# Kernel tuning notes

Measured on AMD Instinct MI355X. Metric: run time of the kernel, lower is better.

Reference implementation:

```python
"""Hybrid autoregressive decoder trunk of DEPTH post-norm (DeepNorm) layers.
Even layers: one combined input projection whose columns are split into
  [retention q | k | v | gate | pooling input]; mixer A = chunkwise multi-scale
  retention (4 heads), mixer B = causal multi-scale pooling (4 channel groups,
  windows 2/4/8/16); outputs concatenated -> one output projection.
Odd layers: mixer C = sliding-window (128) grouped-query attention with learned
  per-head sinks and ALiBi distance penalties, computed in banded 128-blocks.
Every layer: x <- LN(alpha*x + mixer(x)); x <- LN(alpha*x + ConvGLU-FFN(x)).
Input x: (BATCH, SEQ, D_MODEL) float32. Output: (BATCH, SEQ, D_MODEL).
"""
import jax
import jax.numpy as jnp
from jax import lax

D_MODEL = 2048
BATCH = 4
SEQ = 4096
DEPTH = 4

RET_HEAD_DIM = 256
RET_HEADS = (D_MODEL // 2) // RET_HEAD_DIM
RET_WIDTH = RET_HEADS * RET_HEAD_DIM
RET_CHUNK = 128
POOL_WINDOWS = (2, 4, 8, 16)
POOL_WIDTH = D_MODEL - RET_WIDTH
POOL_GROUP = POOL_WIDTH // len(POOL_WINDOWS)
EVEN_IN = 4 * RET_WIDTH + POOL_WIDTH
ATTN_HEAD_DIM = 64
ATTN_Q_HEADS = D_MODEL // ATTN_HEAD_DIM
ATTN_KV_HEADS = ATTN_Q_HEADS // 8
ATTN_GROUP = ATTN_Q_HEADS // ATTN_KV_HEADS
ATTN_Q_WIDTH = ATTN_Q_HEADS * ATTN_HEAD_DIM
ATTN_KV_WIDTH = ATTN_KV_HEADS * ATTN_HEAD_DIM
ODD_IN = ATTN_Q_WIDTH + 2 * ATTN_KV_WIDTH
WINDOW = 128
ATTN_BLOCK = 128
D_FF = 5632
CONV_WIDTH = 3
N_EVEN = (DEPTH + 1) // 2
N_ODD = DEPTH // 2
DEEPNORM_ALPHA = (2 * DEPTH) ** 0.25
DEEPNORM_BETA = (8 * DEPTH) ** -0.25
LN_EPS = 1e-5


def layer_norm(x, g, b):
    xf = x.astype(jnp.float32)
    mu = jnp.mean(xf, axis=-1, keepdims=True)
    var = jnp.mean(jnp.square(xf - mu), axis=-1, keepdims=True)
    return ((xf - mu) * lax.rsqrt(var + LN_EPS) * g + b).astype(x.dtype)


def head_norm(y):
    mu = jnp.mean(y, axis=-1, keepdims=True)
    var = jnp.mean(jnp.square(y - mu), axis=-1, keepdims=True)
    return (y - mu) * lax.rsqrt(var + LN_EPS)


def retention_chunkwise(q, k, v):
    B, S, H, dk = q.shape
    C = RET_CHUNK
    N = S // C
    log_gamma = jnp.log1p(-(2.0 ** (-5.0 - jnp.arange(H, dtype=jnp.float32))))
    qc = q.reshape(B, N, C, H, dk)
    kc = (k * dk ** -0.5).reshape(B, N, C, H, dk)
    vc = v.reshape(B, N, C, H, v.shape[-1])
    pos = jnp.arange(C, dtype=jnp.float32)
    diff = pos[:, None] - pos[None, :]
    decay_in = jnp.where(diff[None] >= 0,
                         jnp.exp(log_gamma[:, None, None] * jnp.maximum(diff, 0.0)[None]), 0.0)
    scores = jnp.einsum('bnihd,bnjhd->bnhij', qc, kc) * decay_in
    inner = jnp.einsum('bnhij,bnjhe->bnihe', scores, vc)
    zeta = jnp.exp(log_gamma[:, None] * (C - 1.0 - pos)[None, :])
    kv = jnp.einsum('bnjhd,hj,bnjhe->bnhde', kc, zeta, vc)
    chunk_decay = jnp.exp(log_gamma * C)[:, None, None]

    def step(state, kv_n):
        return state * chunk_decay + kv_n, state

    init = jnp.zeros((B, H, dk, vc.shape[-1]), jnp.float32)
    _, prev = lax.scan(step, init, jnp.moveaxis(kv, 1, 0))
    prev = jnp.moveaxis(prev, 0, 1)
    xi = jnp.exp(log_gamma[:, None] * (pos + 1.0)[None, :])
    cross = jnp.einsum('bnihd,bnhde,hi->bnihe', qc, prev, xi)
    return (inner + cross).reshape(B, S, H, vc.shape[-1])


def multiscale_pool(u, pool_w, pool_scale):
    B, S, _ = u.shape
    uf = u.astype(jnp.float32)
    cs = jnp.cumsum(uf, axis=1)
    t = jnp.arange(S)
    outs = []
    for gi, w in enumerate(POOL_WINDOWS):
        lo, hi = gi * POOL_GROUP, (gi + 1) * POOL_GROUP
        csg = cs[..., lo:hi]
        lagged = jnp.pad(csg, ((0, 0), (w, 0), (0, 0)))[:, :S]
        count = jnp.minimum(t + 1, w).astype(jnp.float32)[None, :, None]
        pooled = (csg - lagged) / count - uf[..., lo:hi]
        outs.append(pooled @ pool_w[gi].astype(jnp.float32))
    return (jnp.concatenate(outs, axis=-1) * pool_scale.astype(jnp.float32)).astype(u.dtype)


def retention_pool_mixer(x, w_in, pool_w, pool_scale, w_out):
    B, S, _ = x.shape
    h = x @ w_in
    q, k, v, g, u = jnp.split(h, [RET_WIDTH, 2 * RET_WIDTH, 3 * RET_WIDTH, 4 * RET_WIDTH], axis=-1)
    heads = lambda a: a.astype(jnp.float32).reshape(B, S, RET_HEADS, RET_HEAD_DIM)
    y = head_norm(retention_chunkwise(heads(q), heads(k), heads(v))).reshape(B, S, RET_WIDTH)
    y_ret = (jax.nn.silu(g.astype(jnp.float32)) * y).astype(x.dtype)
    y_pool = multiscale_pool(u, pool_w, pool_scale)
    return jnp.concatenate([y_ret, y_pool], axis=-1) @ w_out


def alibi_slopes(n):
    start = 2.0 ** (-8.0 / n)
    return start ** jnp.arange(1, n + 1, dtype=jnp.float32)


def with_prev_block(a):
    pad = [(0, 0), (1, 0)] + [(0, 0)] * (a.ndim - 2)
    prev = jnp.pad(a[:, :-1], pad)
    return jnp.concatenate([prev, a], axis=2)


def swa_sink_attention(x, w_qkv, b_qkv, sinks, w_out):
    B, S, _ = x.shape
    L = ATTN_BLOCK
    NB = S // L
    h = x @ w_qkv + b_qkv
    q, k, v = jnp.split(h, [ATTN_Q_WIDTH, ATTN_Q_WIDTH + ATTN_KV_WIDTH], axis=-1)
    q = q.reshape(B, NB, L, ATTN_KV_HEADS, ATTN_GROUP, ATTN_HEAD_DIM)
    kb = with_prev_block(k.reshape(B, NB, L, ATTN_KV_HEADS, ATTN_HEAD_DIM))
    vb = with_prev_block(v.reshape(B, NB, L, ATTN_KV_HEADS, ATTN_HEAD_DIM))
    scores = jnp.einsum('bnikgd,bnjkd->bnkgij', q, kb).astype(jnp.float32) * ATTN_HEAD_DIM ** -0.5
    i = jnp.arange(L)
    j = jnp.arange(2 * L)
    delta = L + i[:, None] - j[None, :]
    s_pos = jnp.arange(NB)[:, None] * L - L + j[None, :]
    valid = (delta >= 0)[None] & (delta < WINDOW)[None] & (s_pos >= 0)[:, None, :]
    slopes = alibi_slopes(ATTN_Q_HEADS).reshape(ATTN_KV_HEADS, ATTN_GROUP)
    bias = -slopes[:, :, None, None] * delta.astype(jnp.float32)
    scores = jnp.where(valid[None, :, None, None], scores + bias[None, None], -jnp.inf)
    sink = sinks.astype(jnp.float32).reshape(ATTN_KV_HEADS, ATTN_GROUP)[None, None, :, :, None, None]
    m = jnp.maximum(jnp.max(scores, axis=-1, keepdims=True), sink)
    p = jnp.exp(scores - m)
    probs = p / (jnp.sum(p, axis=-1, keepdims=True) + jnp.exp(sink - m))
    o = jnp.einsum('bnkgij,bnjkd->bnikgd', probs.astype(vb.dtype), vb)
    return o.reshape(B, S, ATTN_Q_WIDTH) @ w_out


def conv_glu_ffn(x, w_in, conv_w, conv_b, w_out):
    S = x.shape[1]
    h = x @ w_in
    hp = jnp.pad(h, ((0, 0), (CONV_WIDTH - 1, 0), (0, 0)))
    hc = conv_b + hp[:, 0:S] * conv_w[0]
    for kk in range(1, CONV_WIDTH):
        hc = hc + hp[:, kk:kk + S] * conv_w[kk]
    gate, val = jnp.split(hc, 2, axis=-1)
    return (jax.nn.gelu(gate, approximate=False) * val) @ w_out


def setup_inputs(seed: int = 0) -> dict:
    key = jax.random.key(seed)
    ks = jax.random.split(key, 16)

    def nrm(k, shape, scale):
        return jax.random.normal(k, shape, jnp.float32) * scale

    return {
        'x': nrm(ks[0], (BATCH, SEQ, D_MODEL), 1.0),
        'ln_gain': 1.0 + nrm(ks[1], (DEPTH, 2, D_MODEL), 0.02),
        'ln_bias': nrm(ks[2], (DEPTH, 2, D_MODEL), 0.02),
        'even_w_in': nrm(ks[3], (N_EVEN, D_MODEL, EVEN_IN), D_MODEL ** -0.5),
        'pool_w': nrm(ks[4], (N_EVEN, len(POOL_WINDOWS), POOL_GROUP, POOL_GROUP), POOL_GROUP ** -0.5),
        'pool_scale': 1.0 + nrm(ks[5], (N_EVEN, POOL_WIDTH), 0.1),
        'even_w_out': nrm(ks[6], (N_EVEN, D_MODEL, D_MODEL), DEEPNORM_BETA * D_MODEL ** -0.5),
        'attn_w_qkv': nrm(ks[7], (N_ODD, D_MODEL, ODD_IN), D_MODEL ** -0.5),
        'attn_b_qkv': nrm(ks[8], (N_ODD, ODD_IN), 0.02),
        'attn_sinks': nrm(ks[9], (N_ODD, ATTN_Q_HEADS), 0.5),
        'attn_w_out': nrm(ks[10], (N_ODD, ATTN_Q_WIDTH, D_MODEL), DEEPNORM_BETA * ATTN_Q_WIDTH ** -0.5),
        'ffn_w_in': nrm(ks[11], (DEPTH, D_MODEL, 2 * D_FF), D_MODEL ** -0.5),
        'ffn_conv_w': nrm(ks[12], (DEPTH, CONV_WIDTH, 2 * D_FF), CONV_WIDTH ** -0.5),
        'ffn_conv_b': nrm(ks[13], (DEPTH, 2 * D_FF), 0.02),
        'ffn_w_out': nrm(ks[14], (DEPTH, D_FF, D_MODEL), DEEPNORM_BETA * D_FF ** -0.5),
    }


def reference(x, ln_gain, ln_bias, even_w_in, pool_w, pool_scale, even_w_out,
              attn_w_qkv, attn_b_qkv, attn_sinks, attn_w_out,
              ffn_w_in, ffn_conv_w, ffn_conv_b, ffn_w_out):
    for layer in range(DEPTH):
        li = layer // 2
        if layer % 2 == 0:
            mix = retention_pool_mixer(x, even_w_in[li], pool_w[li], pool_scale[li], even_w_out[li])
        else:
            mix = swa_sink_attention(x, attn_w_qkv[li], attn_b_qkv[li], attn_sinks[li], attn_w_out[li])
        x = layer_norm(DEEPNORM_ALPHA * x + mix, ln_gain[layer, 0], ln_bias[layer, 0])
        ffn = conv_glu_ffn(x, ffn_w_in[layer], ffn_conv_w[layer], ffn_conv_b[layer], ffn_w_out[layer])
        x = layer_norm(DEEPNORM_ALPHA * x + ffn, ln_gain[layer, 1], ln_bias[layer, 1])
    return x
```

## Files before the change

### kernel.hip

```cpp
#include <hip/hip_runtime.h>
#include <hip/hip_cooperative_groups.h>
#include <cstdio>
#include <cstdint>
namespace cg = cooperative_groups;

#define LAS __attribute__((address_space(3)))
typedef unsigned short bf16_t;
typedef short bf16x8 __attribute__((ext_vector_type(8)));
typedef short s16x4 __attribute__((ext_vector_type(4)));
typedef float f32x4 __attribute__((ext_vector_type(4)));
typedef float f32x2 __attribute__((ext_vector_type(2)));
typedef unsigned u32x4 __attribute__((ext_vector_type(4)));
typedef unsigned u32x2 __attribute__((ext_vector_type(2)));
typedef __bf16 bf16x2_t __attribute__((ext_vector_type(2)));

constexpr int NBATCH = 4, SEQ = 4096, M = NBATCH * SEQ, D = 2048;
constexpr int EIN = 5120, OIN = 2560, FF = 5632, FF2 = 11264;
constexpr float ALPHA = 1.6817928305074290f;
constexpr float LN_EPS = 1e-5f;
constexpr float LOG2E = 1.4426950408889634f;

constexpr size_t MiB = 1u << 20;
constexpr size_t WS_EIN = 0 * MiB;
constexpr size_t WS_EOUT = 40 * MiB;
// ... 47 lines not shown
__host__ __device__ __forceinline__ int lds_byte(int r, int c) { const int st = (r >> 4) * 2 + (c >> 5), rr = r & 15, cc = c & 31, ob = rr * 64 + cc * 2; return st * 1024 + (ob ^ (((ob >> 9) & 1) << 5)); }
__host__ __device__ __forceinline__ void stage_rc(int b, int& R, int& C) { const int st = b / 1024, sb = b % 1024, swz = sb ^ (((sb >> 9) & 1) << 5); R = (st >> 1) * 16 + swz / 64; C = (st & 1) * 32 + (swz % 64) / 2; }
__host__ __device__ __forceinline__ int perm32(int rho) { const int n = rho >> 4, i = rho & 15; return 8 * (i >> 2) + 4 * n + (i & 3); }

struct Unit { int pm, pn; };
struct Gemm { const bf16_t* A; const bf16_t* Bt; int lda, ldb, K, a_pn_off; };

struct StaticOrder {
    int nM, nN, nwg, G, c;
    __device__ void init(int M_, int N_, int G_, int c_) { nM = M_ / BM; nN = N_ / BM; nwg = nM * nN; G = G_; c = c_; }
    __device__ bool next(int i, Unit& u) const {
        const long L = (long)i * G + c; if (L >= nwg) return false;
        int wgid = (int)L; { const int q = nwg / NXCD, r = nwg % NXCD, xcd = wgid % NXCD, off = wgid / NXCD; wgid = (xcd < r ? xcd * (q + 1) : r * (q + 1) + (xcd - r) * q) + off; }
        const int nig = WGM * nN, gid = wgid / nig, fm = gid * WGM, gsz = (nM - fm) < WGM ? (nM - fm) : WGM;
        u.pm = fm + ((wgid % nig) % gsz); u.pn = (wgid % nig) / gsz; return true;
    }
};

struct EpiBf16 {
    static constexpr bool PERM = true;
    bf16_t* O; int ldc; const float* bias; const float* scale; int ocol_off;
    __device__ __forceinline__ void operator()(const f32x4 (&acc)[2][2][4][2], const Unit& u, int wr, int wc, int fr, int fq) const {
        const int row0 = u.pm * BM + wr * 64 + fr; const int bcol0 = u.pn * BM + wc * 32 + 8 * fq; const int col0 = ocol_off + bcol0;
        f32x4 bv[2][2], sv[2][2];
#pragma unroll
        for (int bj = 0; bj < 2; ++bj)
#pragma unroll
            for (int n = 0; n < 2; ++n) { bv[bj][n] = bias ? *(const f32x4*)(bias + bcol0 + bj * HALF + 4 * n) : (f32x4){0.f, 0.f, 0.f, 0.f};
                                          sv[bj][n] = scale ? *(const f32x4*)(scale + bcol0 + bj * HALF + 4 * n) : (f32x4){1.f, 1.f, 1.f, 1.f}; }
#pragma unroll
        for (int ai = 0; ai < 2; ++ai)
#pragma unroll
            for (int m = 0; m < 4; ++m) { bf16_t* rowp = O + (size_t)(row0 + ai * HALF + m * 16) * ldc + col0;
#pragma unroll
                for (int bj = 0; bj < 2; ++bj) { f32x4 v0 = (acc[ai][bj][m][0] + bv[bj][0]) * sv[bj][0], v1 = (acc[ai][bj][m][1] + bv[bj][1]) * sv[bj][1];
                    u32x4 w; w.x = pk2(v0[0], v0[1]); w.y = pk2(v0[2], v0[3]); w.z = pk2(v1[0], v1[1]); w.w = pk2(v1[2], v1[3]);
                    *(u32x4*)(rowp + bj * HALF) = w; } }
    }
};
struct EpiRes {
    static constexpr bool PERM = false;
    const float* X; float* Y;
    __device__ __forceinline__ void operator()(const f32x4 (&acc)[2][2][4][2], const Unit& u, int wr, int wc, int fr, int fq) const {
        const int row0 = u.pm * BM + wr * 64 + fr, col0 = u.pn * BM + wc * 32 + 4 * fq;
#pragma unroll
        for (int ai = 0; ai < 2; ++ai)
#pragma unroll
            for (int m = 0; m < 4; ++m) { const size_t off = (size_t)(row0 + ai * HALF + m * 16) * D + col0;
#pragma unroll
                for (int bj = 0; bj < 2; ++bj)
#pragma unroll
                    for (int n = 0; n < 2; ++n) { const f32x4 xv = *(const f32x4*)(X + off + bj * HALF + n * 16); *(f32x4*)(Y + off + bj * HALF + n * 16) = xv * ALPHA + acc[ai][bj][m][n]; }
                asm volatile("" ::: "memory"); }
    }
};

template <class Epi, bool ALIGN_EPI = true>
__device__ __forceinline__ void gemm_phase(LAS unsigned char* lds, const Gemm g, const StaticOrder& S, const Epi& E) {
    int tid = threadIdx.x; asm volatile("" : "+v"(tid));
    const int wid = __builtin_amdgcn_readfirstlane(tid >> 6), lane = tid & 63, wr = wid >> 2, wc = wid & 3, fr = lane & 15, fq = lane >> 4;
    const int K = g.K, nt = K / BK;
    unsigned voffA[2], voffB[2];
#pragma unroll
    for (int i = 0; i < 2; ++i) { int R, C; stage_rc(tid * 16 + i * 8192, R, C); const int Rb = Epi::PERM ? ((R & ~31) + perm32(R & 31)) : R;
        voffA[i] = (unsigned)(R * g.lda + C) * 2u; voffB[i] = (unsigned)(Rb * g.ldb + C) * 2u; }
    const size_t kstep = (size_t)(BK * 2);
    const size_t hA = (size_t)HALF * g.lda * 2, hB = (size_t)HALF * g.ldb * 2;
    const unsigned ldsw = (unsigned)wid * 1024u;
    const int aoff = lds_byte(wr * 64 + fr, fq * 8), boff = lds_byte(wc * 32 + fr, fq * 8);
#define PG8_SA(b, h) (((b) * 2 + (h)) * HTB)
#define PG8_SB(b, h) ((4 + (b) * 2 + (h)) * HTB)
#define PG8_STAGE(bufoff, gbase, voff) do { _Pragma("unroll") for (int _i = 0; _i < 2; ++_i) \
        __builtin_amdgcn_global_load_lds((const unsigned*)((const char*)(gbase) + (voff)[_i]), (LAS unsigned*)(lds + (bufoff) + ldsw + _i * 8192), 16, 0, 0); } while (0)
#define PG8_LDA(dst, b, h) do { _Pragma("unroll") for (int m = 0; m < 4; ++m) _Pragma("unroll") for (int k = 0; k < 2; ++k) dst[m][k] = *(const LAS bf16x8*)(lds + PG8_SA(b, h) + aoff + m * 2048 + k * 1024); } while (0)
#define PG8_LDB(dst, b, h) do { _Pragma("unroll") for (int n = 0; n < 2; ++n) _Pragma("unroll") for (int k = 0; k < 2; ++k) dst[n][k] = *(const LAS bf16x8*)(lds + PG8_SB(b, h) + boff + n * 2048 + k * 1024); } while (0)
#define PG8_MMA(ai, bj, At, Bt) do { __builtin_amdgcn_s_setprio(1); _Pragma("unroll") for (int m = 0; m < 4; ++m) _Pragma("unroll") for (int n = 0; n < 2; ++n) _Pragma("unroll") for (int k = 0; k < 2; ++k) \
        acc[ai][bj][m][n] = __builtin_amdgcn_mfma_f32_16x16x32_bf16(Bt[n][k], At[m][k], acc[ai][bj][m][n], 0, 0, 0); __builtin_amdgcn_s_setprio(0); } while (0)
#define PG8_WAIT_V(n) asm volatile("s_waitcnt vmcnt(" #n ")" ::: "memory")
#define PG8_WAIT_L(n) asm volatile("s_waitcnt lgkmcnt(" #n ")" ::: "memory")
#define PG8_BAR __builtin_amdgcn_s_barrier()
#define PG8_SCHED __builtin_amdgcn_sched_barrier(0)
    Unit cur, nxt; int ui = 0;
    if (!S.next(0, cur)) return;
    f32x4 acc[2][2][4][2];
#pragma unroll
    for (int a = 0; a < 2; ++a)
#pragma unroll
        for (int b = 0; b < 2; ++b)
#pragma unroll
            for (int m = 0; m < 4; ++m)
#pragma unroll
                for (int n = 0; n < 2; ++n) acc[a][b][m][n] = (f32x4){0.f, 0.f, 0.f, 0.f};
    bf16x8 At[4][2], B0[2][2], B1[2][2];
    const char* cA = (const char*)g.A + ((size_t)cur.pm * BM * g.lda + (size_t)cur.pn * g.a_pn_off) * 2; const char* cB = (const char*)g.Bt + (size_t)cur.pn * BM * g.ldb * 2;
    PG8_STAGE(PG8_SB(0, 0), cB, voffB); PG8_STAGE(PG8_SB(0, 1), cB + hB, voffB); PG8_STAGE(PG8_SA(0, 0), cA, voffA); PG8_STAGE(PG8_SA(0, 1), cA + hA, voffA);
    if (wr == 1) PG8_BAR;
    PG8_WAIT_V(2); PG8_BAR;
    PG8_STAGE(PG8_SB(1, 0), cB + kstep, voffB); PG8_STAGE(PG8_SA(1, 0), cA + kstep, voffA); PG8_STAGE(PG8_SB(1, 1), cB + hB + kstep, voffB);
    PG8_WAIT_V(6); PG8_BAR;
    for (;;) {
        const bool has_next = S.next(ui + 1, nxt);
        const char* nA = has_next ? (const char*)g.A + ((size_t)nxt.pm * BM * g.lda + (size_t)nxt.pn * g.a_pn_off) * 2 : cA; const char* nB = has_next ? (const char*)g.Bt + (size_t)nxt.pn * BM * g.ldb * 2 : cB;
        for (int t = 0; t < nt; t += 2) {
            const bool last = (t == nt - 2);
            const char* a1 = cA + (size_t)(t + 1) * kstep;
            const char* a2 = last ? nA : cA + (size_t)(t + 2) * kstep; const char* b2 = last ? nB : cB + (size_t)(t + 2) * kstep;
// ... 105 lines not shown
__device__ __forceinline__ void p0_item(const float* W, int K, int N, bf16_t* WT, int row_off, bool permff, LAS float* scr, int item, int lane) {
    const int nblk = N >> 6, kb = item / nblk, nb = item - kb * nblk, k0 = kb << 6, n0 = nb << 6;
    const float* src = W + (size_t)k0 * N + n0 + lane;
#pragma unroll 16
    for (int kk = 0; kk < 64; ++kk) scr[kk * 65 + lane] = src[(size_t)kk * N];
    asm volatile("s_waitcnt lgkmcnt(0)" ::: "memory");
    int orow0 = row_off + n0;
    if (permff) { orow0 = (n0 < FF) ? ((n0 >> 7) * 256 + (n0 & 127)) : (((n0 - FF) >> 7) * 256 + 128 + ((n0 - FF) & 127)); }
#pragma unroll
    for (int j = 0; j < 8; ++j) { const int id = lane + 64 * j, n = id >> 3, c = id & 7; const LAS float* s = scr + (8 * c) * 65 + n;
        u32x4 o; o.x = pk2(s[0 * 65], s[1 * 65]); o.y = pk2(s[2 * 65], s[3 * 65]); o.z = pk2(s[4 * 65], s[5 * 65]); o.w = pk2(s[6 * 65], s[7 * 65]);
        *(u32x4*)(WT + (size_t)(orow0 + n) * K + k0 + 8 * c) = o; }
    asm volatile("s_waitcnt lgkmcnt(0)" ::: "memory");
}
__device__ __forceinline__ void p0_prologue(const Frame& F0, const Args& a) {
    const Frame F = relaunder(F0);
    LAS float* scr = (LAS float*)(F.lds + F.wave * 16640);
    const int gw = F.bid * 8 + F.wave, NGW = F.G * 8;
    unsigned char* ws = a.ws;
    constexpr int I_EIN = (D / 64) * (EIN / 64), I_SQ = (D / 64) * (D / 64), I_PW = 16, I_QKV = (D / 64) * (OIN / 64), I_F1 = (D / 64) * (FF2 / 64), I_F2 = (FF / 64) * (D / 64);
    constexpr int T0 = 2 * I_EIN, T1 = T0 + 2 * I_SQ, T2 = T1 + 8 * I_PW, T3 = T2 + 2 * I_QKV, T4 = T3 + 2 * I_SQ, T5 = T4 + 4 * I_F1, T6 = T5 + 4 * I_F2;
    for (int it = gw; it < T6; it += NGW) {
        if (it < T0) { const int li = it / I_EIN, r = it - li * I_EIN; p0_item(a.in[3] + (size_t)li * D * EIN, D, EIN, (bf16_t*)(ws + WS_EIN) + (size_t)li * EIN * D, 0, false, scr, r, F.lane); }
        else if (it < T1) { const int x = it - T0, li = x / I_SQ, r = x - li * I_SQ; p0_item(a.in[6] + (size_t)li * D * D, D, D, (bf16_t*)(ws + WS_EOUT) + (size_t)li * D * D, 0, false, scr, r, F.lane); }
        else if (it < T2) { const int x = it - T1, lg = x / I_PW, r = x - lg * I_PW, li = lg >> 2, g = lg & 3; p0_item(a.in[4] + (size_t)lg * 65536, 256, 256, (bf16_t*)(ws + WS_POOLW) + (size_t)li * 1024 * 256, g * 256, false, scr, r, F.lane); }
        else if (it < T3) { const int x = it - T2, li = x / I_QKV, r = x - li * I_QKV; p0_item(a.in[7] + (size_t)li * D * OIN, D, OIN, (bf16_t*)(ws + WS_QKVW) + (size_t)li * OIN * D, 0, false, scr, r, F.lane); }
        else if (it < T4) { const int x = it - T3, li = x / I_SQ, r = x - li * I_SQ; p0_item(a.in[10] + (size_t)li * D * D, D, D, (bf16_t*)(ws + WS_AOUT) + (size_t)li * D * D, 0, false, scr, r, F.lane); }
        else if (it < T5) { const int x = it - T4, l = x / I_F1, r = x - l * I_F1; p0_item(a.in[11] + (size_t)l * D * FF2, D, FF2, (bf16_t*)(ws + WS_F1) + (size_t)l * FF2 * D, 0, true, scr, r, F.lane); }
        else { const int x = it - T5, l = x / I_F2, r = x - l * I_F2; p0_item(a.in[14] + (size_t)l * FF * D, FF, D, (bf16_t*)(ws + WS_F2) + (size_t)l * D * FF, 0, false, scr, r, F.lane); }
    }
    const f32x4* x4 = (const f32x4*)a.in[0]; u32x2* xb = (u32x2*)(ws + WS_XB);
    for (size_t i = (size_t)F.bid * 512 + F.tid; i < (size_t)M * D / 4; i += (size_t)F.G * 512) { const f32x4 v = x4[i]; u32x2 o; o.x = pk2(v[0], v[1]); o.y = pk2(v[2], v[3]); xb[i] = o; }
}

__device__ __forceinline__ void ln_phase(const Frame& F0, const float* Y, const float* g, const float* b, float* XF, bf16_t* XB) {
    const Frame F = relaunder(F0);
    const int gw = F.bid * 8 + F.wave, NGW = F.G * 8;
    for (int row = gw; row < M; row += NGW) {
        const f32x4* yr = (const f32x4*)(Y + (size_t)row * D) + F.lane;
        f32x4 v[8]; float s = 0.f;
#pragma unroll
        for (int j = 0; j < 8; ++j) { v[j] = yr[64 * j]; s += (v[j][0] + v[j][1]) + (v[j][2] + v[j][3]); }
        const float mean = wave_sum(s) * (1.f / D); float s2 = 0.f;
#pragma unroll
        for (int j = 0; j < 8; ++j) { v[j] = v[j] - mean; s2 += (v[j][0] * v[j][0] + v[j][1] * v[j][1]) + (v[j][2] * v[j][2] + v[j][3] * v[j][3]); }
        const float rstd = 1.0f / sqrtf(wave_sum(s2) * (1.f / D) + LN_EPS);
        f32x4* xo = (f32x4*)(XF + (size_t)row * D) + F.lane; u32x2* bo = (u32x2*)(XB + (size_t)row * D) + F.lane;
#pragma unroll
        for (int j = 0; j < 8; ++j) { const f32x4 gg = ((const f32x4*)g)[F.lane + 64 * j], bb = ((const f32x4*)b)[F.lane + 64 * j];
            const f32x4 o = v[j] * rstd * gg + bb; xo[64 * j] = o; u32x2 w; w.x = pk2(o[0], o[1]); w.y = pk2(o[2], o[3]); bo[64 * j] = w; }
    }
}

__device__ __forceinline__ void conv_phase(const Frame& F0, const bf16_t* HF, const float* cw, const float* cb, bf16_t* ACT) {
    const Frame F = relaunder(F0);
    constexpr int NCG = FF / 8, RUN = 32, NRUN = M / RUN;
    for (int it = F.bid * 512 + F.tid; it < NRUN * NCG; it += F.G * 512) {
        const int cgi = it % NCG, run = it / NCG, c = cgi * 8, hg = (c >> 7) * 256 + (c & 127);
        const int t0 = run * RUN, p0 = t0 & (SEQ - 1);
        float wg[3][8], wv[3][8], bg[8], bv[8];
#pragma unroll
        for (int k = 0; k < 3; ++k)
#pragma unroll
            for (int e = 0; e < 8; ++e) { wg[k][e] = cw[(size_t)k * FF2 + c + e]; wv[k][e] = cw[(size_t)k * FF2 + FF + c + e]; }
#pragma unroll
        for (int e = 0; e < 8; ++e) { bg[e] = cb[c + e]; bv[e] = cb[FF + c + e]; }
        float g2[8], g1[8], v2[8], v1[8];
#pragma unroll
        for (int e = 0; e < 8; ++e) { g2[e] = 0.f; g1[e] = 0.f; v2[e] = 0.f; v1[e] = 0.f; }
        if (p0 > 0) {
            const u32x4 a2 = *(const u32x4*)(HF + (size_t)(t0 - 2) * FF2 + hg), a1 = *(const u32x4*)(HF + (size_t)(t0 - 1) * FF2 + hg);
            const u32x4 b2 = *(const u32x4*)(HF + (size_t)(t0 - 2) * FF2 + hg + 128), b1 = *(const u32x4*)(HF + (size_t)(t0 - 1) * FF2 + hg + 128);
#pragma unroll
            for (int e = 0; e < 4; ++e) { g2[2 * e] = bflo(a2[e]); g2[2 * e + 1] = bfhi(a2[e]); g1[2 * e] = bflo(a1[e]); g1[2 * e + 1] = bfhi(a1[e]);
                                          v2[2 * e] = bflo(b2[e]); v2[2 * e + 1] = bfhi(b2[e]); v1[2 * e] = bflo(b1[e]); v1[2 * e + 1] = bfhi(b1[e]); }
        }
        for (int k = 0; k < RUN; ++k) {
            const int t = t0 + k;
            const u32x4 a0 = *(const u32x4*)(HF + (size_t)t * FF2 + hg), b0 = *(const u32x4*)(HF + (size_t)t * FF2 + hg + 128);
            float g0[8], v0[8];
#pragma unroll
            for (int e = 0; e < 4; ++e) { g0[2 * e] = bflo(a0[e]); g0[2 * e + 1] = bfhi(a0[e]); v0[2 * e] = bflo(b0[e]); v0[2 * e + 1] = bfhi(b0[e]); }
            u32x4 o;
#pragma unroll
            for (int e = 0; e < 4; ++e) {
                f32x2 gc, vc;
                gc.x = bg[2 * e] + wg[0][2 * e] * g2[2 * e] + wg[1][2 * e] * g1[2 * e] + wg[2][2 * e] * g0[2 * e];
                gc.y = bg[2 * e + 1] + wg[0][2 * e + 1] * g2[2 * e + 1] + wg[1][2 * e + 1] * g1[2 * e + 1] + wg[2][2 * e + 1] * g0[2 * e + 1];
                vc.x = bv[2 * e] + wv[0][2 * e] * v2[2 * e] + wv[1][2 * e] * v1[2 * e] + wv[2][2 * e] * v0[2 * e];
                vc.y = bv[2 * e + 1] + wv[0][2 * e + 1] * v2[2 * e + 1] + wv[1][2 * e + 1] * v1[2 * e + 1] + wv[2][2 * e + 1] * v0[2 * e + 1];
                const f32x2 ge = gelu_pk(gc);
                o[e] = pk2(ge.x * vc.x, ge.y * vc.y);
            }
            *(u32x4*)(ACT + (size_t)t * FF + c) = o;
#pragma unroll
            for (int e = 0; e < 8; ++e) { g2[e] = g1[e]; g1[e] = g0[e]; v2[e] = v1[e]; v1[e] = v0[e]; }
        }
    }
}

__device__ __forceinline__ void attn_phase(const Frame& F0, const bf16_t* QKV, const float* sinks, bf16_t* MIX) {
    const Frame F = relaunder(F0);
    constexpr int RS = 144;
    LAS unsigned char* Kt = F.lds; LAS unsigned char* Vt = F.lds + 256 * RS;
    const int lane = F.lane, r = lane & 15, g4 = lane >> 4, qq = r >> 2, pp = r & 3;
    for (int u = F.bid; u < 512; u += F.G) {
        const int kvh = u & 3, n = (u >> 2) & 31, b = u >> 7, tok0 = b * SEQ + n * 128;
        for (int c = F.tid; c < 256 * 8; c += 512) { const int row = c >> 3, ch = c & 7; const bool valid = (n > 0) || (row >= 128);
            u32x4 kv = (u32x4){0u, 0u, 0u, 0u}, vv = kv;
            if (valid) { const bf16_t* src = QKV + (size_t)(tok0 - 128 + row) * OIN + 2048 + kvh * 64 + ch * 8; kv = *(const u32x4*)src; vv = *(const u32x4*)(src + 256); }
            *(LAS u32x4*)(Kt + row * RS + ch * 16) = kv; *(LAS u32x4*)(Vt + row * RS + ch * 16) = vv; }
        __syncthreads();
        const int head = kvh * 8 + F.wave;
        const float slope2 = __builtin_amdgcn_exp2f(-0.25f * (float)(head + 1)) * LOG2E, sink2 = sinks[head] * LOG2E;
        for (int rb = 0; rb < 8; ++rb) {
            const bf16_t* qp = QKV + (size_t)(tok0 + 16 * rb + r) * OIN + head * 64 + 8 * g4;
            const bf16x8 q0 = *(const bf16x8*)qp, q1 = *(const bf16x8*)(qp + 32);
            f32x4 s[9];
#pragma unroll
            for (int tt = 0; tt < 9; ++tt) { const LAS unsigned char* kp = Kt + (16 * (rb + tt) + r) * RS + 16 * g4;
                f32x4 acc = (f32x4){0.f, 0.f, 0.f, 0.f};
                acc = mfma16(*(const LAS bf16x8*)kp, q0, acc); acc = mfma16(*(const LAS bf16x8*)(kp + 64), q1, acc); s[tt] = acc; }
            const int i = 16 * rb + r; float mx = -INFINITY;
#pragma unroll
            for (int tt = 0; tt < 9; ++tt)
#pragma unroll
                for (int jj = 0; jj < 4; ++jj) { const int j = 16 * (rb + tt) + 4 * g4 + jj, delta = 128 + i - j; const bool valid = (delta >= 0) && (delta < 128) && ((n > 0) || (j >= 128));
                    const float v = s[tt][jj] * (0.125f * LOG2E) - slope2 * (float)delta; s[tt][jj] = valid ? v : -INFINITY; mx = fmaxf(mx, s[tt][jj]); }
            mx = fmaxf(mx, __shfl_xor(mx, 16)); mx = fmaxf(mx, __shfl_xor(mx, 32)); mx = fmaxf(mx, sink2);
            float sum = 0.f;
#pragma unroll
            for (int tt = 0; tt < 9; ++tt)
#pragma unroll
                for (int jj = 0; jj < 4; ++jj) { const float p = __builtin_amdgcn_exp2f(s[tt][jj] - mx); s[tt][jj] = p; sum += p; }
            sum += __shfl_xor(sum, 16); sum += __shfl_xor(sum, 32);
            const float inv = 1.0f / (sum + __builtin_amdgcn_exp2f(sink2 - mx));
            u32x2 P[10];
#pragma unroll
            for (int tt = 0; tt < 9; ++tt) { P[tt].x = pk2(s[tt][0] * inv, s[tt][1] * inv); P[tt].y = pk2(s[tt][2] * inv, s[tt][3] * inv); }
            P[9] = (u32x2){0u, 0u};
            f32x4 o[4];
#pragma unroll
            for (int te = 0; te < 4; ++te) o[te] = (f32x4){0.f, 0.f, 0.f, 0.f};
#pragma unroll
            for (int pr = 0; pr < 5; ++pr) { const int t0 = 2 * pr, t1 = (pr < 4) ? 2 * pr + 1 : 2 * pr;
                const u32x4 bw = (u32x4){P[t0].x, P[t0].y, P[2 * pr + 1].x, P[2 * pr + 1].y}; const bf16x8 bfrag = __builtin_bit_cast(bf16x8, bw);
                const LAS unsigned char* v0 = Vt + (16 * (rb + t0) + 4 * g4 + qq) * RS + 8 * pp; const LAS unsigned char* v1 = Vt + (16 * (rb + t1) + 4 * g4 + qq) * RS + 8 * pp;
#pragma unroll
                for (int te = 0; te < 4; ++te) o[te] = mfma16(cat8(vtr(v0 + 32 * te), vtr(v1 + 32 * te)), bfrag, o[te]); }
            bf16_t* op = MIX + (size_t)(tok0 + i) * D + head * 64 + 4 * g4;
// ... 103 lines not shown
        __syncthreads();
        f32x4 acc[16];
#pragma unroll
        for (int te = 0; te < 16; ++te) acc[te] = (f32x4){0.f, 0.f, 0.f, 0.f};
        if (n > 0) {
#pragma unroll
            for (int half = 0; half < 2; ++half) {
                for (int c = F.tid; c < 128 * 32; c += 512) { const int row = c >> 5, ch = c & 31;
                    *(LAS u32x4*)(Kt + row * RRS + ch * 16) = *(const u32x4*)(PREVT + (size_t)u * 65536 + (size_t)(128 * half + row) * 256 + ch * 8); }
                __syncthreads();
#pragma unroll
                for (int te = 0; te < 8; ++te) { const LAS unsigned char* pq = Kt + (16 * te + r) * RRS + 16 * g4;
#pragma unroll
                    for (int kk = 0; kk < 8; ++kk) acc[8 * half + te] = mfma16(*(const LAS bf16x8*)(pq + 64 * kk), Qf[kk], acc[8 * half + te]);
                    asm volatile("" : "+v"(acc[8 * half + te])); }
                __syncthreads();
            }
            const float xi = __builtin_amdgcn_exp2f(lg2 * (float)(i + 1));
#pragma unroll
            for (int te = 0; te < 16; ++te) acc[te] = acc[te] * xi;
        }
#pragma unroll
        for (int pr = 0; pr < 4; ++pr) {
            if (2 * pr <= w) { const u32x4 bw = (u32x4){P[2 * pr].x, P[2 * pr].y, P[2 * pr + 1].x, P[2 * pr + 1].y}; const bf16x8 bfrag = __builtin_bit_cast(bf16x8, bw);
                const LAS unsigned char* v0 = Vt + (32 * pr + 4 * g4 + qq) * RRS + 8 * pp;
#pragma unroll
                for (int te = 0; te < 16; ++te) { acc[te] = mfma16(cat8(vtr(v0 + 32 * te), vtr(v0 + 16 * RRS + 32 * te)), bfrag, acc[te]); if ((te & 3) == 3) asm volatile("" : "+v"(acc[te])); } }
        }
        float s = 0.f;
#pragma unroll
        for (int te = 0; te < 16; ++te) s += (acc[te][0] + acc[te][1]) + (acc[te][2] + acc[te][3]);
        s += __shfl_xor(s, 16); s += __shfl_xor(s, 32);
        const float mean = s * (1.f / 256.f); float s2 = 0.f;
#pragma unroll
        for (int te = 0; te < 16; ++te) { acc[te] = acc[te] - mean; s2 += (acc[te][0] * acc[te][0] + acc[te][1] * acc[te][1]) + (acc[te][2] * acc[te][2] + acc[te][3] * acc[te][3]); }
        s2 += __shfl_xor(s2, 16); s2 += __shfl_xor(s2, 32);
        const float rstd = 1.0f / sqrtf(s2 * (1.f / 256.f) + LN_EPS);
        const bf16_t* gp = H5 + (size_t)(tok0 + i) * EIN + 3072 + h * 256 + 4 * g4; bf16_t* op = MIX + (size_t)(tok0 + i) * D + h * 256 + 4 * g4;
#pragma unroll
        for (int te = 0; te < 16; ++te) { const u32x2 gw = *(const u32x2*)(gp + 16 * te); float gv[4] = {bflo(gw.x), bfhi(gw.x), bflo(gw.y), bfhi(gw.y)}; float ov[4];
#pragma unroll
            for (int jj = 0; jj < 4; ++jj) { const float sg = gv[jj] / (1.0f + __builtin_amdgcn_exp2f(-gv[jj] * LOG2E)); ov[jj] = sg * acc[te][jj] * rstd; }
            u32x2 o; o.x = pk2(ov[0], ov[1]); o.y = pk2(ov[2], ov[3]); *(u32x2*)(op + 16 * te) = o; }
        __syncthreads();
    }
}

__global__ void __launch_bounds__(512, 2) fwd_megakernel(Args args) {
    extern __shared__ __attribute__((aligned(16))) unsigned char lds_raw[];
    cg::grid_group grid = cg::this_grid();
    Frame F; F.lds = (LAS unsigned char*)lds_raw; F.tid = threadIdx.x; F.lane = F.tid & 63; F.wave = __builtin_amdgcn_readfirstlane(F.tid >> 6); F.G = gridDim.x; F.bid = blockIdx.x;
    unsigned char* ws = args.ws;
    bf16_t* XB = (bf16_t*)(ws + WS_XB); float* Y = (float*)(ws + WS_Y); bf16_t* MIX = (bf16_t*)(ws + WS_MIX);
    bf16_t* HF = (bf16_t*)(ws + WS_HF); bf16_t* ACT = (bf16_t*)(ws + WS_ACT); bf16_t* H5 = (bf16_t*)(ws + WS_H5); bf16_t* QKV = (bf16_t*)(ws + WS_QKV);
    float* KVT = (float*)(ws + WS_KVT); bf16_t* PREVT = (bf16_t*)(ws + WS_PREVT); bf16_t* POOLED = (bf16_t*)(ws + WS_POOLED);
    float* XF = args.out;

    for (int u = F.tid; u < (LDS_BYTES - MISC_OFF) / 4; u += 512) ((LAS unsigned*)(F.lds + MISC_OFF))[u] = 0u;
    __syncthreads();
    const XcdBarrier bar = xcd_barrier_post((unsigned*)(ws + WS_CTL), (volatile LAS unsigned*)(F.lds + MISC_OFF));
#define GRID_BAR() xcd_barrier(bar)

    p0_prologue(F, args);
    grid.sync();

    for (int layer = 0; layer < 4; ++layer) {
        const int li = layer >> 1;
        const float* xres = (layer == 0) ? args.in[0] : XF;
        if ((layer & 1) == 0) {
            {
                pg8::Gemm g{XB, (const bf16_t*)(ws + WS_EIN) + (size_t)li * EIN * D, D, D, D, 0}; pg8::StaticOrder S; S.init(M, EIN, F.G, F.bid);
                pg8::EpiBf16 E{H5, EIN, nullptr, nullptr, 0};
                pg8::gemm_phase<pg8::EpiBf16, true>(F.lds, g, S, E);
            }
            GRID_BAR();
            ret_kv_phase(F, H5, KVT);
            pooled_phase(F, H5, POOLED);
            GRID_BAR();
            ret_scan_phase(F, KVT, PREVT);
            {
                pg8::Gemm g{POOLED, (const bf16_t*)(ws + WS_POOLW) + (size_t)li * 1024 * 256, 1024, 256, 256, 256}; pg8::StaticOrder S; S.init(M, 1024, F.G, F.bid);
                pg8::EpiBf16 E{MIX, D, nullptr, args.in[5] + (size_t)li * 1024, 1024};
                pg8::gemm_phase<pg8::EpiBf16, true>(F.lds, g, S, E);
            }
            GRID_BAR();
            ret_out_phase(F, H5, PREVT, MIX);
            GRID_BAR();
            {
                pg8::Gemm g{MIX, (const bf16_t*)(ws + WS_EOUT) + (size_t)li * D * D, D, D, D, 0}; pg8::StaticOrder S; S.init(M, D, F.G, F.bid);
                pg8::EpiRes E{xres, Y};
                pg8::gemm_phase<pg8::EpiRes, true>(F.lds, g, S, E);
            }
        } else {
            {
                pg8::Gemm g{XB, (const bf16_t*)(ws + WS_QKVW) + (size_t)li * OIN * D, D, D, D, 0}; pg8::StaticOrder S; S.init(M, OIN, F.G, F.bid);
                pg8::EpiBf16 E{QKV, OIN, args.in[8] + (size_t)li * OIN, nullptr, 0};
                pg8::gemm_phase<pg8::EpiBf16, true>(F.lds, g, S, E);
            }
            GRID_BAR();
            attn_phase(F, QKV, args.in[9] + li * 32, MIX);
            GRID_BAR();
            {
                pg8::Gemm g{MIX, (const bf16_t*)(ws + WS_AOUT) + (size_t)li * D * D, D, D, D, 0}; pg8::StaticOrder S; S.init(M, D, F.G, F.bid);
                pg8::EpiRes E{xres, Y};
                pg8::gemm_phase<pg8::EpiRes, true>(F.lds, g, S, E);
            }
        }
        GRID_BAR();
        ln_phase(F, Y, args.in[1] + (size_t)(layer * 2 + 0) * D, args.in[2] + (size_t)(layer * 2 + 0) * D, XF, XB);
        GRID_BAR();
        {
            pg8::Gemm g{XB, (const bf16_t*)(ws + WS_F1) + (size_t)layer * FF2 * D, D, D, D, 0}; pg8::StaticOrder S; S.init(M, FF2, F.G, F.bid);
            pg8::EpiBf16 E{HF, FF2, nullptr, nullptr, 0};
            pg8::gemm_phase<pg8::EpiBf16, true>(F.lds, g, S, E);
        }
        GRID_BAR();
        conv_phase(F, HF, args.in[12] + (size_t)layer * 3 * FF2, args.in[13] + (size_t)layer * FF2, ACT);
        GRID_BAR();
        {
            pg8::Gemm g{ACT, (const bf16_t*)(ws + WS_F2) + (size_t)layer * D * FF, FF, FF, FF, 0}; pg8::StaticOrder S; S.init(M, D, F.G, F.bid);
            pg8::EpiRes E{XF, Y};
            pg8::gemm_phase<pg8::EpiRes, true>(F.lds, g, S, E);
        }
        GRID_BAR();
        ln_phase(F, Y, args.in[1] + (size_t)(layer * 2 + 1) * D, args.in[2] + (size_t)(layer * 2 + 1) * D, XF, XB);
        GRID_BAR();
    }
}

extern "C" void kernel_launch(void* const* d_in, const int* in_sizes, int n_in, void* d_out, int out_size, void* d_ws, size_t ws_size, hipStream_t stream) {
    static int grid = 0;
    if (grid == 0) {
        if (n_in != 15 || out_size != M * D || ws_size < WS_END) { fprintf(stderr, "kernel_launch: unexpected problem: n_in %d out %d ws %zu (need %zu)\n", n_in, out_size, ws_size, (size_t)WS_END); grid = -1; return; }
        int dev = 0, cus = 0, per_cu = 0;
        hipGetDevice(&dev); hipDeviceGetAttribute(&cus, hipDeviceAttributeMultiprocessorCount, dev);
        if (hipFuncSetAttribute((const void*)fwd_megakernel, hipFuncAttributeMaxDynamicSharedMemorySize, LDS_BYTES) != hipSuccess) { fprintf(stderr, "kernel_launch: hipFuncSetAttribute failed\n"); grid = -1; return; }
        if (hipOccupancyMaxActiveBlocksPerMultiprocessor(&per_cu, (const void*)fwd_megakernel, 512, LDS_BYTES) != hipSuccess || per_cu < 1) { fprintf(stderr, "kernel_launch: occupancy query says %d\n", per_cu); per_cu = 1; }
        (void)hipGetLastError();
        grid = cus;
    }
    if (grid < 0) return;
    Args a{};
    for (int i = 0; i < 15; ++i) a.in[i] = (const float*)d_in[i];
    a.out = (float*)d_out; a.ws = (unsigned char*)d_ws;
    if (hipMemsetAsync((char*)d_ws + WS_CTL, 0, CTL_BYTES, stream) != hipSuccess) { fprintf(stderr, "kernel_launch: memset failed\n"); return; }
    void* kargs[] = {&a};
    hipError_t e = hipLaunchCooperativeKernel((const void*)fwd_megakernel, dim3(grid), dim3(512), kargs, LDS_BYTES, stream);
    if (e != hipSuccess) fprintf(stderr, "kernel_launch: cooperative launch failed: %s (grid %d)\n", hipGetErrorString(e), grid);
}
```

Before: 7.445 ms.

## Fuse causal depthwise conv and GLU into FFN input GEMM epilogue

The FFN up-projection epilogue now computes the width-3 causal conv and GELU gating directly from the fp32 accumulators. It uses DPP lane rotations for row shifts within a fragment and LDS exchange across wave rows, then writes the bf16 activation. Tile-boundary halo rows are written to a small fp32 buffer, and a lightweight fixup phase recomputes the first two rows of each tile. This removes the bf16 round trip of the 11264-wide hidden tensor through HBM and most of the separate conv pass, at the cost of a heavier epilogue, an extra intra-block barrier, and complex halo bookkeeping.

```diff
diff --git a/kernel.hip b/kernel.hip
--- a/kernel.hip
+++ b/kernel.hip
@@ -123,6 +123,71 @@
 #pragma unroll
                     for (int n = 0; n < 2; ++n) { const f32x4 xv = *(const f32x4*)(X + off + bj * HALF + n * 16); *(f32x4*)(Y + off + bj * HALF + n * 16) = xv * ALPHA + acc[ai][bj][m][n]; }
                 asm volatile("" ::: "memory"); }
+    }
+};
+
+__device__ __forceinline__ float dpp_ror1(float v) { return __int_as_float(__builtin_amdgcn_update_dpp(0, __float_as_int(v), 0x121, 0xf, 0xf, false)); }
+__device__ __forceinline__ float dpp_ror2(float v) { return __int_as_float(__builtin_amdgcn_update_dpp(0, __float_as_int(v), 0x122, 0xf, 0xf, false)); }
+struct EpiConvGlu {
+    static constexpr bool PERM = true;
+    bf16_t* ACT; float* HALO; const float* cw; const float* cb; LAS float* xbuf;
+    __device__ __forceinline__ void operator()(const f32x4 (&acc)[2][2][4][2], const Unit& u, int wr, int wc, int fr, int fq) const {
+        const int cl = 32 * wc + 8 * fq;
+        if (fr >= 14) {
+#pragma unroll
+            for (int ai = 0; ai < 2; ++ai)
+#pragma unroll
+                for (int bj = 0; bj < 2; ++bj)
+#pragma unroll
+                    for (int n = 0; n < 2; ++n) *(LAS f32x4*)(xbuf + ((((ai * 2 + wr) * 2 + bj) * 2 + (fr - 14)) * 128 + cl + 4 * n)) = acc[ai][bj][3][n];
+        }
+        if (wr == 0 && fr < 2) {
+#pragma unroll
+            for (int bj = 0; bj < 2; ++bj)
+#pragma unroll
+                for (int n = 0; n < 2; ++n) *(f32x4*)(HALO + (size_t)(u.pm * 4 + fr) * FF2 + u.pn * 256 + bj * 128 + cl + 4 * n) = acc[0][bj][0][n];
+        }
+        if (wr == 1 && fr >= 14) {
+#pragma unroll
+            for (int bj = 0; bj < 2; ++bj)
+#pragma unroll
+                for (int n = 0; n < 2; ++n) *(f32x4*)(HALO + (size_t)(u.pm * 4 + fr - 12) * FF2 + u.pn * 256 + bj * 128 + cl + 4 * n) = acc[1][bj][3][n];
+        }
+        asm volatile("s_waitcnt lgkmcnt(0)" ::: "memory"); __builtin_amdgcn_s_barrier(); asm volatile("" ::: "memory");
+        const int row0 = u.pm * BM + wr * 64 + fr;
+#pragma unroll
+        for (int n = 0; n < 2; ++n) {
+            const int ch = u.pn * 128 + cl + 4 * n;
+            f32x4 w[2][3], bb[2];
+#pragma unroll
+            for (int bj = 0; bj < 2; ++bj) { bb[bj] = *(const f32x4*)(cb + bj * FF + ch);
+#pragma unroll
+                for (int k = 0; k < 3; ++k) w[bj][k] = *(const f32x4*)(cw + (size_t)k * FF2 + bj * FF + ch); }
+#pragma unroll
+            for (int ai = 0; ai < 2; ++ai)
+#pragma unroll
+                for (int m = 0; m < 4; ++m) {
+                    f32x4 cv[2];
+#pragma unroll
+                    for (int bj = 0; bj < 2; ++bj) {
+                        const f32x4 cur = acc[ai][bj][m][n]; f32x4 p1, p2;
+                        if (m > 0) { const f32x4 pb = acc[ai][bj][m > 0 ? m - 1 : 0][n];
+#pragma unroll
+                            for (int j = 0; j < 4; ++j) { const float a1 = dpp_ror1(cur[j]), a2 = dpp_ror2(cur[j]), b1 = dpp_ror1(pb[j]), b2 = dpp_ror2(pb[j]); p1[j] = fr >= 1 ? a1 : b1; p2[j] = fr >= 2 ? a2 : b2; }
+                        } else {
+                            f32x4 x1 = (f32x4){0.f, 0.f, 0.f, 0.f}, x2 = x1;
+                            if (wr == 1 || ai == 1) { const int sai = (wr == 1) ? ai : 0, swr = (wr == 1) ? 0 : 1; const LAS float* xp = xbuf + (((sai * 2 + swr) * 2 + bj) * 2) * 128 + cl + 4 * n;
+                                x1 = *(const LAS f32x4*)(xp + 128); x2 = *(const LAS f32x4*)(xp + (fr & 1) * 128); }
+#pragma unroll
+                            for (int j = 0; j < 4; ++j) { const float a1 = dpp_ror1(cur[j]), a2 = dpp_ror2(cur[j]); p1[j] = fr >= 1 ? a1 : x1[j]; p2[j] = fr >= 2 ? a2 : x2[j]; }
+                        }
+                        cv[bj] = bb[bj] + w[bj][0] * p2 + w[bj][1] * p1 + w[bj][2] * cur;
+                    }
+                    const f32x2 g0 = gelu_pk((f32x2){cv[0][0], cv[0][1]}), g1 = gelu_pk((f32x2){cv[0][2], cv[0][3]});
+                    u32x2 o; o.x = pk2(g0.x * cv[1][0], g0.y * cv[1][1]); o.y = pk2(g1.x * cv[1][2], g1.y * cv[1][3]);
+                    *(u32x2*)(ACT + (size_t)(row0 + ai * HALF + m * 16) * FF + ch) = o;
+                }
+        }
     }
 };
 
@@ -334,50 +399,24 @@
     }
 }
 
-__device__ __forceinline__ void conv_phase(const Frame& F0, const bf16_t* HF, const float* cw, const float* cb, bf16_t* ACT) {
+__device__ __forceinline__ void conv_fixup_phase(const Frame& F0, const float* HALO, const float* cw, const float* cb, bf16_t* ACT) {
     const Frame F = relaunder(F0);
-    constexpr int NCG = FF / 8, RUN = 32, NRUN = M / RUN;
-    for (int it = F.bid * 512 + F.tid; it < NRUN * NCG; it += F.G * 512) {
-        const int cgi = it % NCG, run = it / NCG, c = cgi * 8, hg = (c >> 7) * 256 + (c & 127);
-        const int t0 = run * RUN, p0 = t0 & (SEQ - 1);
-        float wg[3][8], wv[3][8], bg[8], bv[8];
-#pragma unroll
-        for (int k = 0; k < 3; ++k)
-#pragma unroll
-            for (int e = 0; e < 8; ++e) { wg[k][e] = cw[(size_t)k * FF2 + c + e]; wv[k][e] = cw[(size_t)k * FF2 + FF + c + e]; }
-#pragma unroll
-        for (int e = 0; e < 8; ++e) { bg[e] = cb[c + e]; bv[e] = cb[FF + c + e]; }
-        float g2[8], g1[8], v2[8], v1[8];
-#pragma unroll
-        for (int e = 0; e < 8; ++e) { g2[e] = 0.f; g1[e] = 0.f; v2[e] = 0.f; v1[e] = 0.f; }
-        if (p0 > 0) {
-            const u32x4 a2 = *(const u32x4*)(HF + (size_t)(t0 - 2) * FF2 + hg), a1 = *(const u32x4*)(HF + (size_t)(t0 - 1) * FF2 + hg);
-            const u32x4 b2 = *(const u32x4*)(HF + (size_t)(t0 - 2) * FF2 + hg + 128), b1 = *(const u32x4*)(HF + (size_t)(t0 - 1) * FF2 + hg + 128);
-#pragma unroll
-            for (int e = 0; e < 4; ++e) { g2[2 * e] = bflo(a2[e]); g2[2 * e + 1] = bfhi(a2[e]); g1[2 * e] = bflo(a1[e]); g1[2 * e + 1] = bfhi(a1[e]);
-                                          v2[2 * e] = bflo(b2[e]); v2[2 * e + 1] = bfhi(b2[e]); v1[2 * e] = bflo(b1[e]); v1[2 * e + 1] = bfhi(b1[e]); }
-        }
-        for (int k = 0; k < RUN; ++k) {
-            const int t = t0 + k;
-            const u32x4 a0 = *(const u32x4*)(HF + (size_t)t * FF2 + hg), b0 = *(const u32x4*)(HF + (size_t)t * FF2 + hg + 128);
-            float g0[8], v0[8];
-#pragma unroll
-            for (int e = 0; e < 4; ++e) { g0[2 * e] = bflo(a0[e]); g0[2 * e + 1] = bfhi(a0[e]); v0[2 * e] = bflo(b0[e]); v0[2 * e + 1] = bfhi(b0[e]); }
-            u32x4 o;
-#pragma unroll
-            for (int e = 0; e < 4; ++e) {
-                f32x2 gc, vc;
-                gc.x = bg[2 * e] + wg[0][2 * e] * g2[2 * e] + wg[1][2 * e] * g1[2 * e] + wg[2][2 * e] * g0[2 * e];
-                gc.y = bg[2 * e + 1] + wg[0][2 * e + 1] * g2[2 * e + 1] + wg[1][2 * e + 1] * g1[2 * e + 1] + wg[2][2 * e + 1] * g0[2 * e + 1];
-                vc.x = bv[2 * e] + wv[0][2 * e] * v2[2 * e] + wv[1][2 * e] * v1[2 * e] + wv[2][2 * e] * v0[2 * e];
-                vc.y = bv[2 * e + 1] + wv[0][2 * e + 1] * v2[2 * e + 1] + wv[1][2 * e + 1] * v1[2 * e + 1] + wv[2][2 * e + 1] * v0[2 * e + 1];
-                const f32x2 ge = gelu_pk(gc);
-                o[e] = pk2(ge.x * vc.x, ge.y * vc.y);
-            }
-            *(u32x4*)(ACT + (size_t)t * FF + c) = o;
-#pragma unroll
-            for (int e = 0; e < 8; ++e) { g2[e] = g1[e]; g1[e] = g0[e]; v2[e] = v1[e]; v1[e] = v0[e]; }
-        }
+    constexpr int NCQ = FF / 4;
+    for (int it = F.bid * 512 + F.tid; it < 64 * NCQ; it += F.G * 512) {
+        const int pm = it / NCQ, cq = it - pm * NCQ; if ((pm & 15) == 0) continue;
+        const int c = cq * 4, col = (c >> 7) * 256 + (c & 127);
+        f32x4 cv[2][2];
+#pragma unroll
+        for (int bj = 0; bj < 2; ++bj) {
+            const float* hp = HALO + (size_t)(pm * 4) * FF2 + col + bj * 128;
+            const f32x4 hm2 = *(const f32x4*)(hp - 2 * FF2), hm1 = *(const f32x4*)(hp - FF2), h0 = *(const f32x4*)hp, h1 = *(const f32x4*)(hp + FF2);
+            const f32x4 w0 = *(const f32x4*)(cw + bj * FF + c), w1 = *(const f32x4*)(cw + (size_t)FF2 + bj * FF + c), w2 = *(const f32x4*)(cw + (size_t)2 * FF2 + bj * FF + c), b = *(const f32x4*)(cb + bj * FF + c);
+            cv[bj][0] = b + w0 * hm2 + w1 * hm1 + w2 * h0; cv[bj][1] = b + w0 * hm1 + w1 * h0 + w2 * h1;
+        }
+#pragma unroll
+        for (int rr = 0; rr < 2; ++rr) { const f32x2 g0 = gelu_pk((f32x2){cv[0][rr][0], cv[0][rr][1]}), g1 = gelu_pk((f32x2){cv[0][rr][2], cv[0][rr][3]});
+            u32x2 o; o.x = pk2(g0.x * cv[1][rr][0], g0.y * cv[1][rr][1]); o.y = pk2(g1.x * cv[1][rr][2], g1.y * cv[1][rr][3]);
+            *(u32x2*)(ACT + (size_t)(pm * 256 + rr) * FF + c) = o; }
     }
 }
 
@@ -587,7 +626,7 @@
     Frame F; F.lds = (LAS unsigned char*)lds_raw; F.tid = threadIdx.x; F.lane = F.tid & 63; F.wave = __builtin_amdgcn_readfirstlane(F.tid >> 6); F.G = gridDim.x; F.bid = blockIdx.x;
     unsigned char* ws = args.ws;
     bf16_t* XB = (bf16_t*)(ws + WS_XB); float* Y = (float*)(ws + WS_Y); bf16_t* MIX = (bf16_t*)(ws + WS_MIX);
-    bf16_t* HF = (bf16_t*)(ws + WS_HF); bf16_t* ACT = (bf16_t*)(ws + WS_ACT); bf16_t* H5 = (bf16_t*)(ws + WS_H5); bf16_t* QKV = (bf16_t*)(ws + WS_QKV);
+    float* HALO = (float*)(ws + WS_HF); bf16_t* ACT = (bf16_t*)(ws + WS_ACT); bf16_t* H5 = (bf16_t*)(ws + WS_H5); bf16_t* QKV = (bf16_t*)(ws + WS_QKV);
     float* KVT = (float*)(ws + WS_KVT); bf16_t* PREVT = (bf16_t*)(ws + WS_PREVT); bf16_t* POOLED = (bf16_t*)(ws + WS_POOLED);
     float* XF = args.out;
 
@@ -646,11 +685,11 @@
         GRID_BAR();
         {
             pg8::Gemm g{XB, (const bf16_t*)(ws + WS_F1) + (size_t)layer * FF2 * D, D, D, D, 0}; pg8::StaticOrder S; S.init(M, FF2, F.G, F.bid);
-            pg8::EpiBf16 E{HF, FF2, nullptr, nullptr, 0};
-            pg8::gemm_phase<pg8::EpiBf16, true>(F.lds, g, S, E);
+            pg8::EpiConvGlu E{ACT, HALO, args.in[12] + (size_t)layer * 3 * FF2, args.in[13] + (size_t)layer * FF2, (LAS float*)(F.lds + 131072)};
+            pg8::gemm_phase<pg8::EpiConvGlu, true>(F.lds, g, S, E);
         }
         GRID_BAR();
-        conv_phase(F, HF, args.in[12] + (size_t)layer * 3 * FF2, args.in[13] + (size_t)layer * FF2, ACT);
+        conv_fixup_phase(F, HALO, args.in[12] + (size_t)layer * 3 * FF2, args.in[13] + (size_t)layer * FF2, ACT);
         GRID_BAR();
         {
             pg8::Gemm g{ACT, (const bf16_t*)(ws + WS_F2) + (size_t)layer * D * FF, FF, FF, FF, 0}; pg8::StaticOrder S; S.init(M, D, F.G, F.bid);
```

New measurement: 7.060 ms. 5.2% less time.
